# Kernel tuning notes

Hardware: AMD Instinct MI355X
Metric: run time of the kernel (lower is better)

The kernel has to match this reference:

```python
"""Two consecutive layers of a conditioned hybrid decoder trunk with parallel head groups (Hymba-style).

Each layer: adaLN-modulated pre-RMSNorm -> ONE combined input projection whose columns are split among
four token-mixer head groups (short gated conv, stick-breaking attention, MoBA block-sparse attention with
QK-norm + rotary, Conformer convolution module) -> concatenation -> ONE output projection -> gated residual;
then adaLN-modulated pre-RMSNorm -> squared-ReLU MLP -> gated residual. All mixers are causal.

Inputs:
  x          (BATCH, SEQ, D_MODEL) float32   residual stream
  c          (BATCH, D_MODEL)      float32   per-sequence conditioning vector
  positions  (BATCH, SEQ)          int32     absolute positions (rotary)
  per-layer parameters stacked on a leading DEPTH axis
Output:
  (BATCH, SEQ, D_MODEL)
"""
import math
import jax, jax.numpy as jnp
from jax import lax

D_MODEL = 1024
BATCH = 8
SEQ = 8192
DEPTH = 2

N_MIXERS = 4
GROUP_WIDTH = D_MODEL // N_MIXERS
MIX_WIDTH = N_MIXERS * GROUP_WIDTH
HEAD_DIM = 64
N_HEADS = GROUP_WIDTH // HEAD_DIM
IN_WIDTH = 11 * GROUP_WIDTH
SHORT_CONV_WIDTH = 3
CONFORMER_CONV_WIDTH = 31
SB_Q_BLOCK = 128
MOBA_BLOCK = 256
MOBA_TOPK = 3
MOBA_Q_CHUNK = 64
ROPE_THETA = 10000.0
D_FF = 4 * D_MODEL
EPS = 1e-6


def rms_norm(x, g):
    xf = x.astype(jnp.float32)
    y = xf * lax.rsqrt(jnp.mean(xf * xf, axis=-1, keepdims=True) + EPS)
    return (y * g.astype(jnp.float32)).astype(x.dtype)


def layer_norm(x, g, b):
    xf = x.astype(jnp.float32)
    mu = jnp.mean(xf, axis=-1, keepdims=True)
    var = jnp.mean(jnp.square(xf - mu), axis=-1, keepdims=True)
    y = (xf - mu) * lax.rsqrt(var + EPS)
    return (y * g.astype(jnp.float32) + b.astype(jnp.float32)).astype(x.dtype)


def causal_depthwise_conv(x, w):
    k = w.shape[0]
    ch = x.shape[-1]
    return lax.conv_general_dilated(
        x, w.astype(x.dtype)[:, None, :], window_strides=(1,), padding=[(k - 1, 0)],
        dimension_numbers=('NWC', 'WIO', 'NWC'), feature_group_count=ch)


def to_heads(t):
    b, s, _ = t.shape
    return t.reshape(b, s, N_HEADS, HEAD_DIM).transpose(0, 2, 1, 3)


def from_heads(t):
    b, h, s, d = t.shape
    return t.transpose(0, 2, 1, 3).reshape(b, s, h * d)


def apply_rope(t, positions):
    half = HEAD_DIM // 2
    inv_freq = jnp.exp(-math.log(ROPE_THETA) * jnp.arange(half, dtype=jnp.float32) / half)
    ang = positions.astype(jnp.float32)[:, None, :, None] * inv_freq
    cos, sin = jnp.cos(ang), jnp.sin(ang)
    tf = t.astype(jnp.float32)
    t1, t2 = tf[..., :half], tf[..., half:]
    return jnp.concatenate([t1 * cos - t2 * sin, t2 * cos + t1 * sin], axis=-1).astype(t.dtype)


def stick_breaking_attention(q, k, v):
    b, h, s, d = q.shape
    nq = s // SB_Q_BLOCK
    scale = 1.0 / math.sqrt(d)
    q_blocks = q.reshape(b, h, nq, SB_Q_BLOCK, d).transpose(2, 0, 1, 3, 4)
    starts = jnp.arange(nq, dtype=jnp.int32) * SB_Q_BLOCK
    kf = k.astype(jnp.float32)
    vf = v.astype(jnp.float32)
    kpos = jnp.arange(s, dtype=jnp.int32)

    def block(args):
        qi, start = args
        z = jnp.einsum('bhqd,bhkd->bhqk', qi.astype(jnp.float32), kf) * scale
        qpos = start + jnp.arange(SB_Q_BLOCK, dtype=jnp.int32)
        mask = kpos[None, :] < qpos[:, None]
        log_1mb = jnp.where(mask, jax.nn.log_sigmoid(-z), 0.0)
        suffix = lax.cumsum(log_1mb, axis=3, reverse=True) - log_1mb
        a = jnp.where(mask, jnp.exp(jax.nn.log_sigmoid(z) + suffix), 0.0)
        return jnp.einsum('bhqk,bhkd->bhqd', a, vf)

    out = lax.map(block, (q_blocks, starts))
    return out.transpose(1, 2, 0, 3, 4).reshape(b, h, s, d).astype(q.dtype)


def moba_attention(q, k, v):
    b, h, s, d = q.shape
    nb = -(-s // MOBA_BLOCK)
    pad = nb * MOBA_BLOCK - s
    kp = jnp.pad(k, ((0, 0), (0, 0), (0, pad), (0, 0)))
    vp = jnp.pad(v, ((0, 0), (0, 0), (0, pad), (0, 0)))
    k_blocks = kp.reshape(b, h, nb, MOBA_BLOCK, d)
    v_blocks = vp.reshape(b, h, nb, MOBA_BLOCK, d)
    k_mean = jnp.mean(k_blocks.astype(jnp.float32), axis=3)
    topk = min(MOBA_TOPK, nb)
    scale = 1.0 / math.sqrt(d)
    nq = s // MOBA_Q_CHUNK
    q_chunks = q.reshape(b, h, nq, MOBA_Q_CHUNK, d).transpose(2, 0, 1, 3, 4)
    starts = jnp.arange(nq, dtype=jnp.int32) * MOBA_Q_CHUNK
    bidx = jnp.arange(b)[:, None, None, None]
    hidx = jnp.arange(h)[None, :, None, None]
    block_ids = jnp.arange(nb, dtype=jnp.int32)

    def chunk(args):
        qi, start = args
        qf = qi.astype(jnp.float32)
        own = start // MOBA_BLOCK
        gate = jnp.einsum('bhqd,bhnd->bhqn', qf, k_mean)
        gate = jnp.where(block_ids < own, gate, -jnp.inf)
        _, idx = lax.top_k(gate, topk)
        sel_valid = jnp.arange(topk, dtype=jnp.int32) < own
        kg = k_blocks[bidx, hidx, idx].astype(jnp.float32)
        vg = v_blocks[bidx, hidx, idx].astype(jnp.float32)
        s_sel = jnp.einsum('bhqd,bhqnkd->bhqnk', qf, kg) * scale
        s_sel = jnp.where(sel_valid[:, None], s_sel, -jnp.inf)
        s_sel = s_sel.reshape(b, h, MOBA_Q_CHUNK, topk * MOBA_BLOCK)
        k_own = lax.dynamic_slice_in_dim(kp, own * MOBA_BLOCK, MOBA_BLOCK, axis=2).astype(jnp.float32)
        v_own = lax.dynamic_slice_in_dim(vp, own * MOBA_BLOCK, MOBA_BLOCK, axis=2).astype(jnp.float32)
        s_own = jnp.einsum('bhqd,bhkd->bhqk', qf, k_own) * scale
        qpos = start + jnp.arange(MOBA_Q_CHUNK, dtype=jnp.int32)
        kpos = own * MOBA_BLOCK + jnp.arange(MOBA_BLOCK, dtype=jnp.int32)
        s_own = jnp.where(kpos[None, :] <= qpos[:, None], s_own, -jnp.inf)
        p = jax.nn.softmax(jnp.concatenate([s_sel, s_own], axis=-1), axis=-1)
        p_sel, p_own = p[..., :topk * MOBA_BLOCK], p[..., topk * MOBA_BLOCK:]
        vg = vg.reshape(b, h, MOBA_Q_CHUNK, topk * MOBA_BLOCK, d)
        return (jnp.einsum('bhqm,bhqmd->bhqd', p_sel, vg)
                + jnp.einsum('bhqk,bhkd->bhqd', p_own, v_own))

    out = lax.map(chunk, (q_chunks, starts))
    return out.transpose(1, 2, 0, 3, 4).reshape(b, h, s, d).astype(q.dtype)


def qk_norm(t, g):
    return rms_norm(t, g)


def hybrid_layer(x, c_act, positions, w_ada, b_ada, g_norm1, w_in, w_sconv, w_cconv, b_cconv,
                 g_cln, b_cln, g_q, g_k, w_out, g_norm2, w_mlp1, w_mlp2):
    G = GROUP_WIDTH
    mod = (c_act @ w_ada + b_ada)[:, None, :]
    shift1, scale1, gate1, shift2, scale2, gate2 = jnp.split(mod, 6, axis=-1)

    hcur = rms_norm(x, g_norm1) * (1.0 + scale1) + shift1
    proj = hcur @ w_in
    sc_b, sc_c, sc_h = proj[..., 0:G], proj[..., G:2 * G], proj[..., 2 * G:3 * G]
    sb_q, sb_k, sb_v = proj[..., 3 * G:4 * G], proj[..., 4 * G:5 * G], proj[..., 5 * G:6 * G]
    mb_q, mb_k, mb_v = proj[..., 6 * G:7 * G], proj[..., 7 * G:8 * G], proj[..., 8 * G:9 * G]
    cf_a, cf_g = proj[..., 9 * G:10 * G], proj[..., 10 * G:11 * G]

    y_a = sc_b * causal_depthwise_conv(sc_c * sc_h, w_sconv)
    y_b = from_heads(stick_breaking_attention(to_heads(sb_q), to_heads(sb_k), to_heads(sb_v)))
    q = apply_rope(qk_norm(to_heads(mb_q), g_q), positions)
    k = apply_rope(qk_norm(to_heads(mb_k), g_k), positions)
    y_c = from_heads(moba_attention(q, k, to_heads(mb_v)))
    u = cf_a * jax.nn.sigmoid(cf_g)
    u = causal_depthwise_conv(u, w_cconv) + b_cconv
    y_d = jax.nn.silu(layer_norm(u, g_cln, b_cln))

    mix = jnp.concatenate([y_a, y_b, y_c, y_d], axis=-1) @ w_out
    x = x + gate1 * mix

    h2 = rms_norm(x, g_norm2) * (1.0 + scale2) + shift2
    f = jnp.square(jax.nn.relu(h2 @ w_mlp1)) @ w_mlp2
    return x + gate2 * f


def setup_inputs(seed: int = 0) -> dict:
    key = jax.random.key(seed)
    ks = jax.random.split(key, 18)
    nrm = jax.random.normal
    f32 = jnp.float32
    G = GROUP_WIDTH
    x = nrm(ks[0], (BATCH, SEQ, D_MODEL), f32)
    c = nrm(ks[1], (BATCH, D_MODEL), f32)
    offsets = jax.random.randint(ks[2], (BATCH, 1), 0, 4096, dtype=jnp.int32)
    positions = (offsets + jnp.arange(SEQ, dtype=jnp.int32)[None, :]).astype(jnp.int32)
    w_ada = nrm(ks[3], (DEPTH, D_MODEL, 6 * D_MODEL), f32) * (0.5 * D_MODEL ** -0.5)
    b_ada = 0.02 * nrm(ks[4], (DEPTH, 6 * D_MODEL), f32)
    g_norm1 = 1.0 + 0.05 * nrm(ks[5], (DEPTH, D_MODEL), f32)
    w_in = nrm(ks[6], (DEPTH, D_MODEL, IN_WIDTH), f32) * D_MODEL ** -0.5
    w_sconv = nrm(ks[7], (DEPTH, SHORT_CONV_WIDTH, G), f32) * SHORT_CONV_WIDTH ** -0.5
    w_cconv = nrm(ks[8], (DEPTH, CONFORMER_CONV_WIDTH, G), f32) * CONFORMER_CONV_WIDTH ** -0.5
    b_cconv = 0.02 * nrm(ks[9], (DEPTH, G), f32)
    g_cln = 1.0 + 0.05 * nrm(ks[10], (DEPTH, G), f32)
    b_cln = 0.02 * nrm(ks[11], (DEPTH, G), f32)
    g_q = 1.0 + 0.05 * nrm(ks[12], (DEPTH, HEAD_DIM), f32)
    g_k = 1.0 + 0.05 * nrm(ks[13], (DEPTH, HEAD_DIM), f32)
    w_out = nrm(ks[14], (DEPTH, MIX_WIDTH, D_MODEL), f32) * MIX_WIDTH ** -0.5
    g_norm2 = 1.0 + 0.05 * nrm(ks[15], (DEPTH, D_MODEL), f32)
    w_mlp1 = nrm(ks[16], (DEPTH, D_MODEL, D_FF), f32) * D_MODEL ** -0.5
    w_mlp2 = nrm(ks[17], (DEPTH, D_FF, D_MODEL), f32) * D_FF ** -0.5
    return {'x': x, 'c': c, 'positions': positions, 'w_ada': w_ada, 'b_ada': b_ada,
            'g_norm1': g_norm1, 'w_in': w_in, 'w_sconv': w_sconv, 'w_cconv': w_cconv,
            'b_cconv': b_cconv, 'g_cln': g_cln, 'b_cln': b_cln, 'g_q': g_q, 'g_k': g_k,
            'w_out': w_out, 'g_norm2': g_norm2, 'w_mlp1': w_mlp1, 'w_mlp2': w_mlp2}


def reference(x, c, positions, w_ada, b_ada, g_norm1, w_in, w_sconv, w_cconv, b_cconv,
              g_cln, b_cln, g_q, g_k, w_out, g_norm2, w_mlp1, w_mlp2):
    c_act = jax.nn.silu(c)
    for l in range(DEPTH):
        x = hybrid_layer(x, c_act, positions, w_ada[l], b_ada[l], g_norm1[l], w_in[l],
                         w_sconv[l], w_cconv[l], b_cconv[l], g_cln[l], b_cln[l],
                         g_q[l], g_k[l], w_out[l], g_norm2[l], w_mlp1[l], w_mlp2[l])
    return x
```

## Files before the change

kernel.hip:

```cpp
#include <hip/hip_runtime.h>
#include <hip/hip_cooperative_groups.h>
#include <cstdio>
#include <cstdint>
namespace cg = cooperative_groups;
namespace pg8 {
#define PG8_LAS __attribute__((address_space(3)))
typedef unsigned short bf16_t;
typedef short bf16x8 __attribute__((ext_vector_type(8)));
typedef float f32x4 __attribute__((ext_vector_type(4)));
typedef unsigned u32x4 __attribute__((ext_vector_type(4)));
constexpr int BM = 256, BK = 64, HALF = 128, HTB = HALF * BK * 2  , STAGE_BYTES = 8 * HTB, NXCD = 8, WGM = 8;

__host__ __device__ __forceinline__ int lds_byte(int r, int c) { const int st = (r >> 4) * 2 + (c >> 5), rr = r & 15, cc = c & 31, ob = rr * 64 + cc * 2; return st * 1024 + (ob ^ (((ob >> 9) & 1) << 5)); }
__host__ __device__ __forceinline__ void stage_rc(int b, int& R, int& C) { const int st = b / 1024, sb = b % 1024, swz = sb ^ (((sb >> 9) & 1) << 5); R = (st >> 1) * 16 + swz / 64; C = (st & 1) * 32 + (swz % 64) / 2; }
__host__ __device__ __forceinline__ int perm32(int rho) { const int n = rho >> 4, i = rho & 15; return 8 * (i >> 2) + 4 * n + (i & 3); }

struct Unit { int pm, pn; };
struct Gemm { const bf16_t* A; const bf16_t* Bt; int M, N, K; };

struct StaticOrder {
    int nM, nN, nwg, G, c;
    __host__ __device__ void init(int M, int N, int G_, int c_) { nM = M / BM; nN = N / BM; nwg = nM * nN; G = G_; c = c_; }
    __host__ __device__ bool next(int i, Unit& u) const {
        const long L = (long)i * G + c; if (L >= nwg) return false;
        int wgid = (int)L; { const int q = nwg / NXCD, r = nwg % NXCD, xcd = wgid % NXCD, off = wgid / NXCD; wgid = (xcd < r ? xcd * (q + 1) : r * (q + 1) + (xcd - r) * q) + off; }
        const int nig = WGM * nN, gid = wgid / nig, fm = gid * WGM, gsz = (nM - fm) < WGM ? (nM - fm) : WGM;
        u.pm = fm + ((wgid % nig) % gsz); u.pn = (wgid % nig) / gsz; return true;
    }
    __device__ __forceinline__ void a_ready(const Unit&) const {}
    __device__ __forceinline__ void done(const Unit&) const {}
};
__device__ __forceinline__ unsigned cvt_pk_bf16(float lo, float hi) { unsigned r; asm volatile("v_cvt_pk_bf16_f32 %0, %1, %2" : "=v"(r) : "v"(lo), "v"(hi)); return r; }
typedef float f32x2 __attribute__((ext_vector_type(2)));
__device__ __forceinline__ unsigned short bf16_1(float v) { return (unsigned short)(cvt_pk_bf16(v, v) & 0xffffu); }
struct EpiProj {
    static constexpr bool PERM = true, AFTER_DRAIN = false;
    bf16_t* O; int ldc; bf16_t* vt_sb; bf16_t* vt_mb;
    __device__ __forceinline__ void operator()(const f32x4 (&acc)[2][2][4][2], const Unit& u, int wr, int wc, int fr, int fq) const {
        if (u.pn == 5 || u.pn == 8) {
            bf16_t* vt = (u.pn == 5) ? vt_sb : vt_mb;
            const int b = u.pm >> 5, s0 = (u.pm & 31) * 256 + wr * 64 + fr;
#pragma unroll
            for (int bj = 0; bj < 2; ++bj)
#pragma unroll
                for (int n = 0; n < 2; ++n)
#pragma unroll
                    for (int e = 0; e < 4; ++e) {
                        const int c = 128 * bj + 32 * wc + 8 * fq + 4 * n + e;
                        bf16_t* col = vt + ((size_t)((b * 4 + (c >> 6)) * 64 + (c & 63))) * 8192 + s0;
#pragma unroll
                        for (int ai = 0; ai < 2; ++ai)
#pragma unroll
                            for (int m = 0; m < 4; ++m) col[ai * 128 + m * 16] = bf16_1(acc[ai][bj][m][n][e]);
                    }
        } else {
            const int row0 = u.pm * BM + wr * 64 + fr, col0 = u.pn * BM + wc * 32 + 8 * fq;
#pragma unroll
            for (int ai = 0; ai < 2; ++ai)
#pragma unroll
                for (int m = 0; m < 4; ++m) { bf16_t* rowp = O + (size_t)(row0 + ai * HALF + m * 16) * ldc + col0;
#pragma unroll
                    for (int bj = 0; bj < 2; ++bj) { const f32x4 v0 = acc[ai][bj][m][0], v1 = acc[ai][bj][m][1];
                        u32x4 w; w.x = cvt_pk_bf16(v0[0], v0[1]); w.y = cvt_pk_bf16(v0[2], v0[3]); w.z = cvt_pk_bf16(v1[0], v1[1]); w.w = cvt_pk_bf16(v1[2], v1[3]);
                        *(u32x4*)(rowp + bj * HALF) = w; } }
        }
    }
};
struct EpiRelu2 {
    static constexpr bool PERM = true, AFTER_DRAIN = false;
    bf16_t* O; int ldc;
    __device__ __forceinline__ void operator()(const f32x4 (&acc)[2][2][4][2], const Unit& u, int wr, int wc, int fr, int fq) const {
        const int row0 = u.pm * BM + wr * 64 + fr, col0 = u.pn * BM + wc * 32 + 8 * fq;
#pragma unroll
        for (int ai = 0; ai < 2; ++ai)
#pragma unroll
            for (int m = 0; m < 4; ++m) { bf16_t* rowp = O + (size_t)(row0 + ai * HALF + m * 16) * ldc + col0;
#pragma unroll
                for (int bj = 0; bj < 2; ++bj) { f32x4 v0 = acc[ai][bj][m][0], v1 = acc[ai][bj][m][1];
#pragma unroll
                    for (int e = 0; e < 4; ++e) { const float a0 = fmaxf(v0[e], 0.f), a1 = fmaxf(v1[e], 0.f); v0[e] = a0 * a0; v1[e] = a1 * a1; }
                    u32x4 w; w.x = cvt_pk_bf16(v0[0], v0[1]); w.y = cvt_pk_bf16(v0[2], v0[3]); w.z = cvt_pk_bf16(v1[0], v1[1]); w.w = cvt_pk_bf16(v1[2], v1[3]);
                    *(u32x4*)(rowp + bj * HALF) = w; } }
    }
};
struct EpiRes {
    static constexpr bool PERM = false, AFTER_DRAIN = false;
    const float* base; float* out; const float* gate;
    __device__ __forceinline__ void operator()(const f32x4 (&acc)[2][2][4][2], const Unit& u, int wr, int wc, int fr, int fq) const {
        const float* g = gate + (size_t)(u.pm >> 5) * 6144;
        const int col0 = u.pn * BM + wc * 32 + 4 * fq;
        f32x4 gv[2][2];
#pragma unroll
        for (int bj = 0; bj < 2; ++bj)
#pragma unroll
            for (int n = 0; n < 2; ++n) gv[bj][n] = *(const f32x4*)(g + col0 + bj * HALF + n * 16);
#pragma unroll
        for (int ai = 0; ai < 2; ++ai)
#pragma unroll
            for (int m = 0; m < 4; ++m) { const size_t off = (size_t)(u.pm * BM + ai * HALF + wr * 64 + m * 16 + fr) * 1024 + col0;
#pragma unroll
                for (int bj = 0; bj < 2; ++bj)
#pragma unroll
                    for (int n = 0; n < 2; ++n) { const f32x4 bs = *(const f32x4*)(base + off + bj * HALF + n * 16);
                        *(f32x4*)(out + off + bj * HALF + n * 16) = bs + gv[bj][n] * acc[ai][bj][m][n]; } }
    }
};
template <class Epi, class Sched, bool ALIGN_EPI = false, bool SP2 = false>
__device__ __forceinline__ void gemm_phase(PG8_LAS unsigned char* lds, const Gemm g, const Sched& S, const Epi& E, int tid_in) {
    int tid_l = tid_in; asm volatile("" : "+v"(tid_l));
    const int tid = tid_l, wid = __builtin_amdgcn_readfirstlane(tid >> 6), lane = tid & 63, wr = wid >> 2, wc = wid & 3, fr = lane & 15, fq = lane >> 4;
    const int K = g.K, nt = K / BK;
    unsigned voffA[2], voffB[2];
#pragma unroll
    for (int i = 0; i < 2; ++i) { int R, C; stage_rc(tid * 16 + i * 8192, R, C); const int Rb = Epi::PERM ? ((R & ~31) + perm32(R & 31)) : R;
        voffA[i] = (unsigned)(R * K + C) * 2u; voffB[i] = (unsigned)(Rb * K + C) * 2u; }
    const size_t kstep = (size_t)(BK * 2);
    const size_t hstep = (size_t)HALF * K * 2;
    const size_t tstep = 2 * hstep;
    const unsigned ldsw = (unsigned)wid * 1024u;
    const int aoff = lds_byte(wr * 64 + fr, fq * 8), boff = lds_byte(wc * 32 + fr, fq * 8);
#define PG8_SA(b, h) (((b) * 2 + (h)) * HTB)
#define PG8_SB(b, h) ((4 + (b) * 2 + (h)) * HTB)
#define PG8_STAGE(bufoff, gbase, voff) do { _Pragma("unroll") for (int _i = 0; _i < 2; ++_i) \
        __builtin_amdgcn_global_load_lds((const unsigned*)((const char*)(gbase) + (voff)[_i]), (PG8_LAS unsigned*)(lds + (bufoff) + ldsw + _i * 8192), 16, 0, 0); } while (0)
#define PG8_LDA(dst, b, h) do { _Pragma("unroll") for (int m = 0; m < 4; ++m) _Pragma("unroll") for (int k = 0; k < 2; ++k) dst[m][k] = *(const PG8_LAS bf16x8*)(lds + PG8_SA(b, h) + aoff + m * 2048 + k * 1024); } while (0)
#define PG8_LDB(dst, b, h) do { _Pragma("unroll") for (int n = 0; n < 2; ++n) _Pragma("unroll") for (int k = 0; k < 2; ++k) dst[n][k] = *(const PG8_LAS bf16x8*)(lds + PG8_SB(b, h) + boff + n * 2048 + k * 1024); } while (0)
#define PG8_MMA(ai, bj, At, Bt) do { __builtin_amdgcn_s_setprio(1); _Pragma("unroll") for (int m = 0; m < 4; ++m) _Pragma("unroll") for (int n = 0; n < 2; ++n) _Pragma("unroll") for (int k = 0; k < 2; ++k) \
        acc[ai][bj][m][n] = __builtin_amdgcn_mfma_f32_16x16x32_bf16(Bt[n][k], At[m][k], acc[ai][bj][m][n], 0, 0, 0); __builtin_amdgcn_s_setprio(0); } while (0)
#define PG8_WAIT_V(n) asm volatile("s_waitcnt vmcnt(" #n ")" ::: "memory")
#define PG8_WAIT_L(n) asm volatile("s_waitcnt lgkmcnt(" #n ")" ::: "memory")
#define PG8_BAR __builtin_amdgcn_s_barrier()
#define PG8_SCHED __builtin_amdgcn_sched_barrier(0)
    Unit cur, nxt; int ui = 0;
    if (!S.next(0, cur)) return;
    f32x4 acc[2][2][4][2];
#pragma unroll
    for (int a = 0; a < 2; ++a)
// ... 65 lines not shown
            for (int b = 0; b < 2; ++b)
#pragma unroll
                for (int m = 0; m < 4; ++m)
#pragma unroll
                    for (int n = 0; n < 2; ++n) acc[a][b][m][n] = (f32x4){0.f, 0.f, 0.f, 0.f};
        cur = nxt; cA = nA; cB = nB; ++ui;
        if constexpr (ALIGN_EPI) { if (wr == 1) PG8_BAR; }
    }
    PG8_WAIT_V(0);
    if constexpr (!ALIGN_EPI) { if (wr == 0) PG8_BAR; }
    PG8_BAR;
    if constexpr (Epi::AFTER_DRAIN) { E.fused(acc, cur, wr, wc, fr, fq, lds, wid, lane); S.done(cur); }
#undef PG8_SA
#undef PG8_SB
#undef PG8_STAGE
#undef PG8_LDA
#undef PG8_LDB
#undef PG8_MMA
#undef PG8_WAIT_V
#undef PG8_WAIT_L
#undef PG8_BAR
#undef PG8_SCHED
}
}

constexpr int NB = 8, SEQ = 8192, DM = 1024, MTOK = NB * SEQ, INW = 2816, FF = 4096, NWAVES = 8;
constexpr size_t MiB = 1u << 20;
constexpr size_t WS_CTL = 1 * MiB, CTL_ZERO_BYTES = 16384;
constexpr size_t WS_MOD = 0, WS_KMEAN = 512 * 1024;
constexpr size_t WS_WIN = 2 * MiB, WS_WOUT = 14 * MiB, WS_W1 = 18 * MiB, WS_W2 = 34 * MiB;
constexpr size_t WS_VTSB = 50 * MiB, WS_VTMB = 82 * MiB;
constexpr size_t WS_XN = 128 * MiB, WS_Y = 256 * MiB, WS_PROJ = 384 * MiB;
constexpr size_t WS_POUT = WS_XN;
constexpr size_t WS_PML = 896 * MiB, WS_QM = 904 * MiB, WS_SQ = 906 * MiB, WS_END = 908 * MiB;
constexpr int LDS_BYTES = 135168;
constexpr int N_PHASES = 21;

typedef unsigned short bf16;
typedef short bf16x8 __attribute__((ext_vector_type(8)));
typedef float f32x4 __attribute__((ext_vector_type(4)));
typedef float f32x2 __attribute__((ext_vector_type(2)));
typedef float f32x16 __attribute__((ext_vector_type(16)));
typedef unsigned u32x4 __attribute__((ext_vector_type(4)));
typedef unsigned u32x2 __attribute__((ext_vector_type(2)));
typedef __bf16 bf16x2_t __attribute__((ext_vector_type(2)));
#define LAS __attribute__((address_space(3)))
__device__ __forceinline__ unsigned pk2(float lo, float hi) { f32x2 v = {lo, hi}; bf16x2_t b = __builtin_convertvector(v, bf16x2_t); return __builtin_bit_cast(unsigned, b); }
__device__ __forceinline__ float bflo(unsigned w) { return __uint_as_float(w << 16); }
__device__ __forceinline__ float bfhi(unsigned w) { return __uint_as_float(w & 0xffff0000u); }
__device__ __forceinline__ void unpack8(const u32x4 w, float (&f)[8]) {
    f[0] = bflo(w.x); f[1] = bfhi(w.x); f[2] = bflo(w.y); f[3] = bfhi(w.y); f[4] = bflo(w.z); f[5] = bfhi(w.z); f[6] = bflo(w.w); f[7] = bfhi(w.w); }
__device__ __forceinline__ u32x4 pack8(const float (&f)[8]) { u32x4 w; w.x = pk2(f[0], f[1]); w.y = pk2(f[2], f[3]); w.z = pk2(f[4], f[5]); w.w = pk2(f[6], f[7]); return w; }
__device__ __forceinline__ float wave_sum(float v) {
#pragma unroll
    for (int o = 1; o < 64; o <<= 1) v += __shfl_xor(v, o);
    return v;
}
__device__ __forceinline__ float ex2(float x) { return __builtin_amdgcn_exp2f(x); }
__device__ __forceinline__ float lg2(float x) { return __builtin_amdgcn_logf(x); }

struct Args { const float* in[18]; float* out; unsigned char* ws; int ph_lo, ph_hi; };

__device__ __forceinline__ void p0_transpose_item(const float* W, int K, int N, bf16* WT, LAS float* scr, int item, int lane) {
    const int nblk = N / 32, kb = item / nblk, nb = item % nblk, k0 = 64 * kb, n0 = 32 * nb;
#pragma unroll 8
    for (int i = 0; i < 32; ++i) { const int kk = 2 * i + (lane >> 5); scr[kk * 33 + (lane & 31)] = W[(size_t)(k0 + kk) * N + n0 + (lane & 31)]; }
    asm volatile("s_waitcnt lgkmcnt(0)" ::: "memory");
    const int c = lane & 7;
#pragma unroll
// ... 18 lines not shown
#pragma unroll
            for (int b = 0; b < 8; ++b) acc[b] = 0.f;
            for (int k = wave * 128; k < wave * 128 + 128; k += 4) {
                const float w0 = W[(size_t)k * 6144], w1 = W[(size_t)(k + 1) * 6144], w2 = W[(size_t)(k + 2) * 6144], w3 = W[(size_t)(k + 3) * 6144];
#pragma unroll
                for (int b = 0; b < 8; ++b) { const f32x4 cv = *(const f32x4*)(cact + b * 1024 + k); acc[b] += cv.x * w0 + cv.y * w1 + cv.z * w2 + cv.w * w3; }
            }
#pragma unroll
            for (int b = 0; b < 8; ++b) red[(wave * 8 + b) * 64 + lane] = acc[b];
            __syncthreads();
            { const int b = tid >> 6, j = tid & 63; float s = 0.f;
#pragma unroll
              for (int w = 0; w < 8; ++w) s += red[(w * 8 + b) * 64 + j];
              mod[(size_t)(l * 8 + b) * 6144 + cgp * 64 + j] = s + b_ada[l * 6144 + cgp * 64 + j]; }
            __syncthreads();
        }
        __syncthreads();
    }
    {
        LAS float* scr = (LAS float*)((LAS unsigned char*)lds + wave * 16384);
        const int gw = bx * NWAVES + wave, NGW = G * NWAVES;
        constexpr int I_IN = (DM / 64) * (INW / 32), I_OUT = (DM / 64) * (DM / 32), I_1 = (DM / 64) * (FF / 32), I_2 = (FF / 64) * (DM / 32);
        constexpr int PER_L = I_IN + I_OUT + I_1 + I_2;
        for (int it = gw; it < 2 * PER_L; it += NGW) {
            const int l = it / PER_L; int r = it % PER_L;
            if (r < I_IN) { p0_transpose_item(a.in[6] + (size_t)l * DM * INW, DM, INW, (bf16*)(a.ws + WS_WIN) + (size_t)l * INW * DM, scr, r, lane); continue; } r -= I_IN;
            if (r < I_OUT) { p0_transpose_item(a.in[14] + (size_t)l * DM * DM, DM, DM, (bf16*)(a.ws + WS_WOUT) + (size_t)l * DM * DM, scr, r, lane); continue; } r -= I_OUT;
            if (r < I_1) { p0_transpose_item(a.in[16] + (size_t)l * DM * FF, DM, FF, (bf16*)(a.ws + WS_W1) + (size_t)l * FF * DM, scr, r, lane); continue; } r -= I_1;
            p0_transpose_item(a.in[17] + (size_t)l * FF * DM, FF, DM, (bf16*)(a.ws + WS_W2) + (size_t)l * DM * FF, scr, r, lane);
        }
    }
}

__device__ __forceinline__ void norm_phase(const float* x, bf16* xn, const float* g, const float* mod_l, int shift_chunk, int gw, int NGW, int lane) {
    for (int r0 = gw * 32; r0 < MTOK; r0 += NGW * 32) {
        const float* mb = mod_l + (size_t)(r0 >> 13) * 6144 + shift_chunk * 1024;
        f32x4 gs[4], sh[4];
#pragma unroll
        for (int j = 0; j < 4; ++j) { const int c = 4 * lane + 256 * j; const f32x4 g4 = *(const f32x4*)(g + c), sc = *(const f32x4*)(mb + 1024 + c); sh[j] = *(const f32x4*)(mb + c); gs[j] = g4 * (1.f + sc); }
#pragma unroll 2
        for (int i = 0; i < 32; ++i) {
            const float* xr = x + (size_t)(r0 + i) * DM + 4 * lane;
            f32x4 v[4]; float ss = 0.f;
#pragma unroll
            for (int j = 0; j < 4; ++j) { v[j] = *(const f32x4*)(xr + 256 * j); ss += (v[j].x * v[j].x + v[j].y * v[j].y) + (v[j].z * v[j].z + v[j].w * v[j].w); }
            const float rstd = rsqrtf(wave_sum(ss) * (1.f / DM) + 1e-6f);
            bf16* orow = xn + (size_t)(r0 + i) * DM + 4 * lane;
#pragma unroll
            for (int j = 0; j < 4; ++j) { const f32x4 o = v[j] * rstd * gs[j] + sh[j]; u32x2 w; w.x = pk2(o.x, o.y); w.y = pk2(o.z, o.w); *(u32x2*)(orow + 256 * j) = w; }
        }
    }
}

__device__ __forceinline__ void sc_item(const bf16* proj, bf16* Y, const float* wsc, int item, int tid) {
    const int cgp = tid & 31, ts = tid >> 5;
    float w[3][8];
#pragma unroll
    for (int k = 0; k < 3; ++k)
#pragma unroll
        for (int e = 0; e < 8; ++e) w[k][e] = wsc[k * 256 + cgp * 8 + e];
    const int r0 = item * 64;
#pragma unroll
    for (int p = 0; p < 4; ++p) {
        const int row = r0 + p * 16 + ts, t = row & (SEQ - 1);
        const bf16* pr = proj + (size_t)row * INW + cgp * 8;
        const u32x4 Bv = *(const u32x4*)pr;
        float acc[8];
#pragma unroll
        for (int e = 0; e < 8; ++e) acc[e] = 0.f;
#pragma unroll
        for (int k = 0; k < 3; ++k) { const int dt = 2 - k;
            if (t - dt >= 0) { const bf16* q = pr - (size_t)dt * INW; const u32x4 Cv = *(const u32x4*)(q + 256), Hv = *(const u32x4*)(q + 512); float c[8], h[8]; unpack8(Cv, c); unpack8(Hv, h);
#pragma unroll
                for (int e = 0; e < 8; ++e) acc[e] += w[k][e] * (c[e] * h[e]); } }
        float bb[8]; unpack8(Bv, bb);
#pragma unroll
        for (int e = 0; e < 8; ++e) bb[e] *= acc[e];
        *(u32x4*)(Y + (size_t)row * DM + cgp * 8) = pack8(bb);
    }
}

__device__ __forceinline__ void cf_item(const bf16* proj, bf16* Y, const float* wcc, const float* bcc, const float* gcl, const float* bcl, unsigned char* lds, int item, int tid, int lane, int wave) {
    float* U = (float*)lds;
    float* CO = (float*)(lds + 62 * 256 * 4);
// ... 376 lines not shown
            const unsigned tg = og / nx;
            if (og + 1u == (tg + 1u) * nx) xb_add(&bar[XB_TOPGEN], 1u);
            else XB_SPIN(xb_ld(&bar[XB_TOPGEN]) == tg, bar);
            __builtin_amdgcn_fence(__ATOMIC_ACQUIRE, "agent");
            xb_add(&bar[XB_XGEN(b.x)], 1u);
            asm volatile("s_waitcnt vmcnt(0)" ::: "memory");
        } else {
            XB_SPIN(xb_ld(&bar[XB_XGEN(b.x)]) == gen, bar);
            __builtin_amdgcn_fence(__ATOMIC_ACQUIRE, "agent");
            asm volatile("s_waitcnt vmcnt(0)" ::: "memory");
        }
    }
    __syncthreads();
}
#ifndef MK_PER_PHASE
#define MK_PER_PHASE 0
#endif
__global__ void __launch_bounds__(NWAVES * 64, 2) hybrid_fwd(Args a) {
    extern __shared__ __attribute__((aligned(16))) unsigned char lds[];
    cg::grid_group grid = cg::this_grid();
    const int G0 = gridDim.x, bx0 = blockIdx.x;
    volatile LAS unsigned* MISC = (volatile LAS unsigned*)((LAS unsigned char*)lds + 131072);
    if (threadIdx.x < 32) MISC[threadIdx.x] = 0u;
    __syncthreads();
    const int wave0 = __builtin_amdgcn_readfirstlane((int)threadIdx.x >> 6);
#define PHASE_IDS int lane = (int)__builtin_amdgcn_mbcnt_hi(~0u, __builtin_amdgcn_mbcnt_lo(~0u, 0u)); asm volatile("" : "+v"(lane)); int bx = bx0, G = G0; asm volatile("" : "+s"(bx), "+s"(G));   \
    const int wave = wave0; const int tid = wave * 64 + lane; const int gw = bx * NWAVES + wave, NGW = G * NWAVES; const int vcu = (G % 8 == 0) ? (bx % 8) * (G / 8) + bx / 8 : bx; (void)tid; (void)gw; (void)NGW; (void)vcu;
    XcdBarrier bar = xcd_barrier_post((unsigned*)(a.ws + WS_CTL), MISC + 8, threadIdx.x == 0);
    unsigned char* ws = a.ws;
    float* mod = (float*)(ws + WS_MOD);
    float* kmean = (float*)(ws + WS_KMEAN);
    bf16* XN = (bf16*)(ws + WS_XN); bf16* Yb = (bf16*)(ws + WS_Y); bf16* PROJ = (bf16*)(ws + WS_PROJ); bf16* HB = (bf16*)(ws + WS_PROJ);
    bf16* VTSB = (bf16*)(ws + WS_VTSB); bf16* VTMB = (bf16*)(ws + WS_VTMB);
    bf16* POUT = (bf16*)(ws + WS_POUT); f32x2* PML = (f32x2*)(ws + WS_PML); unsigned* QM = (unsigned*)(ws + WS_QM); unsigned long long* SQ = (unsigned long long*)(ws + WS_SQ);
    const int lo = a.ph_lo, hi_ = a.ph_hi; (void)lo; (void)hi_;
#if MK_PER_PHASE
#define IN(k) (lo <= (k) && (k) < hi_)
#define SEAM(k) do { if (IN(k) && IN((k) + 1)) grid.sync(); } while (0)
#else
#define IN(k) true
#define SEAM(k) do { unsigned ln_ = __builtin_amdgcn_mbcnt_hi(~0u, __builtin_amdgcn_mbcnt_lo(~0u, 0u)); asm volatile("" : "+v"(ln_)); const bool t0_ = (wave0 == 0) && (ln_ == 0u); xcd_barrier(bar, t0_); } while (0)
#endif

#ifndef NO_P0
    if (IN(0)) { PHASE_IDS p0_prologue(a, lds, tid, lane, wave, bx, G); }
#endif
    grid.sync();
    for (int l = 0; l < 2; ++l) {
        const int pb = 1 + 10 * l;
        const float* mod_l = mod + (size_t)l * 8 * 6144;
        const float* xin = (l == 0) ? a.in[0] : a.out;
        if (IN(pb + 0)) { PHASE_IDS norm_phase(xin, XN, a.in[5] + l * DM, mod_l, 0, gw, NGW, lane); }
        SEAM(pb + 0);
        if (IN(pb + 1)) { PHASE_IDS
            pg8::Gemm g{XN, (const bf16*)(ws + WS_WIN) + (size_t)l * INW * DM, MTOK, INW, DM}; pg8::StaticOrder S; S.init(MTOK, INW, G, bx);
            pg8::EpiProj E{PROJ, INW, VTSB, VTMB};
#ifndef NO_G1
            pg8::gemm_phase<pg8::EpiProj, pg8::StaticOrder, true, true>((PG8_LAS unsigned char*)lds, g, S, E, tid);
#endif
        }
        SEAM(pb + 1);
        if (IN(pb + 2)) { PHASE_IDS
#ifndef NO_PREP
            for (int it = bx; it < 256; it += G) prep_item(PROJ, (const int*)a.in[2], a.in[12] + l * 64, a.in[13] + l * 64, kmean, lds, it, tid);
#endif
#ifndef NO_CF
            for (int it = bx; it < MTOK / 32; it += G) cf_item(PROJ, Yb, a.in[8] + l * 31 * 256, a.in[9] + l * 256, a.in[10] + l * 256, a.in[11] + l * 256, lds, it, tid, lane, wave);
#endif
#ifndef NO_SC
            for (int it = bx; it < MTOK / 64; it += G) sc_item(PROJ, Yb, a.in[7] + l * 3 * 256, it, tid);
#endif
#ifndef NO_SB
            for (int it = vcu * NWAVES + wave; it < 32 * 256; it += NGW) sb_item(PROJ, VTSB, Yb, it >> 8, it & 255, lane);
#endif
        }
        SEAM(pb + 2);
        if (IN(pb + 3)) { PHASE_IDS
#ifndef NO_MOBA
            for (int it = vcu * NWAVES + wave; it < 32 * 128; it += NGW) moba_select(PROJ, kmean, QM, SQ, it >> 7, it & 127, lane);
#endif
        }
        SEAM(pb + 3);
        if (IN(pb + 4)) { PHASE_IDS
#ifndef NO_MOBA
            for (int wi = vcu * NWAVES + wave; wi < 32 * 64; wi += NGW) moba_past(PROJ, VTMB, QM, SQ, POUT, PML, wi >> 6, wi & 63, lane);
#endif
        }
        SEAM(pb + 4);
        if (IN(pb + 5)) { PHASE_IDS
#ifndef NO_MOBA
            for (int it = vcu * NWAVES + wave; it < 32 * 256; it += NGW) moba_own(PROJ, VTMB, POUT, PML, Yb, it >> 8, it & 255, lane);
#endif
        }
        SEAM(pb + 5);
        if (IN(pb + 6)) { PHASE_IDS
            pg8::Gemm g{Yb, (const bf16*)(ws + WS_WOUT) + (size_t)l * DM * DM, MTOK, DM, DM}; pg8::StaticOrder S; S.init(MTOK, DM, G, bx);
            pg8::EpiRes E{xin, a.out, mod_l + 2 * 1024};
#ifndef NO_G2
            pg8::gemm_phase<pg8::EpiRes, pg8::StaticOrder, true, true>((PG8_LAS unsigned char*)lds, g, S, E, tid);
#endif
        }
        SEAM(pb + 6);
        if (IN(pb + 7)) { PHASE_IDS norm_phase(a.out, XN, a.in[15] + l * DM, mod_l, 3, gw, NGW, lane); }
        SEAM(pb + 7);
        if (IN(pb + 8)) { PHASE_IDS
            pg8::Gemm g{XN, (const bf16*)(ws + WS_W1) + (size_t)l * FF * DM, MTOK, FF, DM}; pg8::StaticOrder S; S.init(MTOK, FF, G, bx);
            pg8::EpiRelu2 E{HB, FF};
#ifndef NO_G3
            pg8::gemm_phase<pg8::EpiRelu2, pg8::StaticOrder, true, true>((PG8_LAS unsigned char*)lds, g, S, E, tid);
#endif
        }
        SEAM(pb + 8);
        if (IN(pb + 9)) { PHASE_IDS
            pg8::Gemm g{HB, (const bf16*)(ws + WS_W2) + (size_t)l * DM * FF, MTOK, DM, FF}; pg8::StaticOrder S; S.init(MTOK, DM, G, bx);
            pg8::EpiRes E{a.out, a.out, mod_l + 5 * 1024};
#ifndef NO_G4
            pg8::gemm_phase<pg8::EpiRes, pg8::StaticOrder, true, true>((PG8_LAS unsigned char*)lds, g, S, E, tid);
#endif
        }
        SEAM(pb + 9);
    }
#undef IN
#undef SEAM
}

extern "C" void kernel_launch(void* const* d_in, const int* in_sizes, int n_in, void* d_out, int out_size, void* d_ws, size_t ws_size, hipStream_t stream) {
    static int grid = 0;
    if (grid == 0) {
        if (n_in != 18 || out_size != MTOK * DM || ws_size < WS_END) { fprintf(stderr, "kernel_launch: unexpected shapes (n_in %d out %d ws %zu)\n", n_in, out_size, ws_size); grid = -1; return; }
        int dev = 0, cus = 0, per_cu = 0;
        hipGetDevice(&dev); hipDeviceGetAttribute(&cus, hipDeviceAttributeMultiprocessorCount, dev);
        if (hipFuncSetAttribute((const void*)hybrid_fwd, hipFuncAttributeMaxDynamicSharedMemorySize, LDS_BYTES) != hipSuccess) { fprintf(stderr, "kernel_launch: hipFuncSetAttribute failed\n"); grid = -1; return; }
        if (hipOccupancyMaxActiveBlocksPerMultiprocessor(&per_cu, (const void*)hybrid_fwd, NWAVES * 64, LDS_BYTES) != hipSuccess || per_cu < 1) { fprintf(stderr, "kernel_launch: occupancy query says %d\n", per_cu); per_cu = 1; }
        (void)hipGetLastError();
        grid = cus * per_cu;
    }
    if (grid < 0) return;
    if (hipMemsetAsync((char*)d_ws + WS_CTL, 0, CTL_ZERO_BYTES, stream) != hipSuccess) { fprintf(stderr, "kernel_launch: memset failed\n"); return; }
    Args a{};
    for (int i = 0; i < 18; ++i) a.in[i] = (const float*)d_in[i];
    a.out = (float*)d_out; a.ws = (unsigned char*)d_ws;
#if MK_PER_PHASE
    for (int p = 0; p < N_PHASES; ++p) { a.ph_lo = p; a.ph_hi = p + 1; void* args[] = {&a};
        hipError_t e = hipLaunchCooperativeKernel((const void*)hybrid_fwd, dim3(grid), dim3(NWAVES * 64), args, LDS_BYTES, stream);
        if (e != hipSuccess) { fprintf(stderr, "cooperative launch failed (phase %d): %s (grid %d)\n", p, hipGetErrorString(e), grid); break; } }
#else
    a.ph_lo = 0; a.ph_hi = N_PHASES; void* args[] = {&a};
    hipError_t e = hipLaunchCooperativeKernel((const void*)hybrid_fwd, dim3(grid), dim3(NWAVES * 64), args, LDS_BYTES, stream);
    if (e != hipSuccess) fprintf(stderr, "cooperative launch failed: %s (grid %d)\n", hipGetErrorString(e), grid);
#endif
}
```

Before: 4.864 ms.

## Fuse adaLN RMSNorm into residual GEMM epilogues and fold shift into projection bias

Removes the standalone norm phases. Each residual GEMM epilogue now also writes the gain-scaled bf16 input for the next GEMM and accumulates per-row sum of squares with atomics. The following GEMM epilogue applies the rsqrt row scale and a precomputed per-batch bias (shift times W), which is built once up front. This cuts three grid syncs and a full re-read of the fp32 residual per norm. In exchange it adds atomics, a small extra GEMV phase, and a slight numerical change because normalization is applied after the matmul rather than before bf16 quantization.

```diff
diff --git a/kernel.hip b/kernel.hip
--- a/kernel.hip
+++ b/kernel.hip
@@ -35,8 +35,18 @@
 __device__ __forceinline__ unsigned short bf16_1(float v) { return (unsigned short)(cvt_pk_bf16(v, v) & 0xffffu); }
 struct EpiProj {
     static constexpr bool PERM = true, AFTER_DRAIN = false;
-    bf16_t* O; int ldc; bf16_t* vt_sb; bf16_t* vt_mb;
+    bf16_t* O; int ldc; bf16_t* vt_sb; bf16_t* vt_mb; const float* rowss; const float* bias2;
     __device__ __forceinline__ void operator()(const f32x4 (&acc)[2][2][4][2], const Unit& u, int wr, int wc, int fr, int fq) const {
+        const float* bb = bias2 + (size_t)(u.pm >> 5) * ldc + u.pn * BM + wc * 32 + 8 * fq;
+        f32x4 bv[2][2]; float rs[2][4];
+#pragma unroll
+        for (int bj = 0; bj < 2; ++bj)
+#pragma unroll
+            for (int n = 0; n < 2; ++n) bv[bj][n] = *(const f32x4*)(bb + bj * HALF + 4 * n);
+#pragma unroll
+        for (int ai = 0; ai < 2; ++ai)
+#pragma unroll
+            for (int m = 0; m < 4; ++m) rs[ai][m] = rsqrtf(rowss[u.pm * BM + ai * HALF + wr * 64 + m * 16 + fr] * (1.f / 1024.f) + 1e-6f);
         if (u.pn == 5 || u.pn == 8) {
             bf16_t* vt = (u.pn == 5) ? vt_sb : vt_mb;
             const int b = u.pm >> 5, s0 = (u.pm & 31) * 256 + wr * 64 + fr;
@@ -51,7 +61,7 @@
 #pragma unroll
                         for (int ai = 0; ai < 2; ++ai)
 #pragma unroll
-                            for (int m = 0; m < 4; ++m) col[ai * 128 + m * 16] = bf16_1(acc[ai][bj][m][n][e]);
+                            for (int m = 0; m < 4; ++m) col[ai * 128 + m * 16] = bf16_1(acc[ai][bj][m][n][e] * rs[ai][m] + bv[bj][n][e]);
                     }
         } else {
             const int row0 = u.pm * BM + wr * 64 + fr, col0 = u.pn * BM + wc * 32 + 8 * fq;
@@ -60,7 +70,7 @@
 #pragma unroll
                 for (int m = 0; m < 4; ++m) { bf16_t* rowp = O + (size_t)(row0 + ai * HALF + m * 16) * ldc + col0;
 #pragma unroll
-                    for (int bj = 0; bj < 2; ++bj) { const f32x4 v0 = acc[ai][bj][m][0], v1 = acc[ai][bj][m][1];
+                    for (int bj = 0; bj < 2; ++bj) { const f32x4 v0 = acc[ai][bj][m][0] * rs[ai][m] + bv[bj][0], v1 = acc[ai][bj][m][1] * rs[ai][m] + bv[bj][1];
                         u32x4 w; w.x = cvt_pk_bf16(v0[0], v0[1]); w.y = cvt_pk_bf16(v0[2], v0[3]); w.z = cvt_pk_bf16(v1[0], v1[1]); w.w = cvt_pk_bf16(v1[2], v1[3]);
                         *(u32x4*)(rowp + bj * HALF) = w; } }
         }
@@ -68,15 +78,21 @@
 };
 struct EpiRelu2 {
     static constexpr bool PERM = true, AFTER_DRAIN = false;
-    bf16_t* O; int ldc;
+    bf16_t* O; int ldc; const float* rowss; const float* bias2;
     __device__ __forceinline__ void operator()(const f32x4 (&acc)[2][2][4][2], const Unit& u, int wr, int wc, int fr, int fq) const {
         const int row0 = u.pm * BM + wr * 64 + fr, col0 = u.pn * BM + wc * 32 + 8 * fq;
+        const float* bb = bias2 + (size_t)(u.pm >> 5) * ldc + col0;
+        f32x4 bv[2][2];
+#pragma unroll
+        for (int bj = 0; bj < 2; ++bj)
+#pragma unroll
+            for (int n = 0; n < 2; ++n) bv[bj][n] = *(const f32x4*)(bb + bj * HALF + 4 * n);
 #pragma unroll
         for (int ai = 0; ai < 2; ++ai)
 #pragma unroll
-            for (int m = 0; m < 4; ++m) { bf16_t* rowp = O + (size_t)(row0 + ai * HALF + m * 16) * ldc + col0;
-#pragma unroll
-                for (int bj = 0; bj < 2; ++bj) { f32x4 v0 = acc[ai][bj][m][0], v1 = acc[ai][bj][m][1];
+            for (int m = 0; m < 4; ++m) { bf16_t* rowp = O + (size_t)(row0 + ai * HALF + m * 16) * ldc + col0; const float rs = rsqrtf(rowss[row0 + ai * HALF + m * 16] * (1.f / 1024.f) + 1e-6f);
+#pragma unroll
+                for (int bj = 0; bj < 2; ++bj) { f32x4 v0 = acc[ai][bj][m][0] * rs + bv[bj][0], v1 = acc[ai][bj][m][1] * rs + bv[bj][1];
 #pragma unroll
                     for (int e = 0; e < 4; ++e) { const float a0 = fmaxf(v0[e], 0.f), a1 = fmaxf(v1[e], 0.f); v0[e] = a0 * a0; v1[e] = a1 * a1; }
                     u32x4 w; w.x = cvt_pk_bf16(v0[0], v0[1]); w.y = cvt_pk_bf16(v0[2], v0[3]); w.z = cvt_pk_bf16(v1[0], v1[1]); w.w = cvt_pk_bf16(v1[2], v1[3]);
@@ -84,25 +100,32 @@
     }
 };
 struct EpiRes {
-    static constexpr bool PERM = false, AFTER_DRAIN = false;
-    const float* base; float* out; const float* gate;
+    static constexpr bool PERM = true, AFTER_DRAIN = false;
+    const float* base; float* out; const float* gate; bf16_t* xn; float* rowss; const float* gnext; const float* scnext;
     __device__ __forceinline__ void operator()(const f32x4 (&acc)[2][2][4][2], const Unit& u, int wr, int wc, int fr, int fq) const {
         const float* g = gate + (size_t)(u.pm >> 5) * 6144;
-        const int col0 = u.pn * BM + wc * 32 + 4 * fq;
-        f32x4 gv[2][2];
+        const int col0 = u.pn * BM + wc * 32 + 8 * fq;
+        f32x4 gv[2][2], gs[2][2];
 #pragma unroll
         for (int bj = 0; bj < 2; ++bj)
 #pragma unroll
-            for (int n = 0; n < 2; ++n) gv[bj][n] = *(const f32x4*)(g + col0 + bj * HALF + n * 16);
+            for (int n = 0; n < 2; ++n) { gv[bj][n] = *(const f32x4*)(g + col0 + bj * HALF + n * 4);
+                if (xn) gs[bj][n] = *(const f32x4*)(gnext + col0 + bj * HALF + n * 4) * (1.f + *(const f32x4*)(scnext + (size_t)(u.pm >> 5) * 6144 + col0 + bj * HALF + n * 4));
+                else gs[bj][n] = (f32x4){0.f, 0.f, 0.f, 0.f}; }
 #pragma unroll
         for (int ai = 0; ai < 2; ++ai)
 #pragma unroll
-            for (int m = 0; m < 4; ++m) { const size_t off = (size_t)(u.pm * BM + ai * HALF + wr * 64 + m * 16 + fr) * 1024 + col0;
-#pragma unroll
-                for (int bj = 0; bj < 2; ++bj)
-#pragma unroll
-                    for (int n = 0; n < 2; ++n) { const f32x4 bs = *(const f32x4*)(base + off + bj * HALF + n * 16);
-                        *(f32x4*)(out + off + bj * HALF + n * 16) = bs + gv[bj][n] * acc[ai][bj][m][n]; } }
+            for (int m = 0; m < 4; ++m) { const int row = u.pm * BM + ai * HALF + wr * 64 + m * 16 + fr; const size_t off = (size_t)row * 1024 + col0; float ss = 0.f;
+#pragma unroll
+                for (int bj = 0; bj < 2; ++bj) {
+                    const f32x4 b0 = *(const f32x4*)(base + off + bj * HALF), b1 = *(const f32x4*)(base + off + bj * HALF + 4);
+                    const f32x4 o0 = b0 + gv[bj][0] * acc[ai][bj][m][0], o1 = b1 + gv[bj][1] * acc[ai][bj][m][1];
+                    *(f32x4*)(out + off + bj * HALF) = o0; *(f32x4*)(out + off + bj * HALF + 4) = o1;
+                    if (xn) { const f32x4 y0 = o0 * gs[bj][0], y1 = o1 * gs[bj][1];
+                        u32x4 w; w.x = cvt_pk_bf16(y0[0], y0[1]); w.y = cvt_pk_bf16(y0[2], y0[3]); w.z = cvt_pk_bf16(y1[0], y1[1]); w.w = cvt_pk_bf16(y1[2], y1[3]);
+                        *(u32x4*)(xn + off + bj * HALF) = w;
+                        ss += ((o0[0] * o0[0] + o0[1] * o0[1]) + (o0[2] * o0[2] + o0[3] * o0[3])) + ((o1[0] * o1[0] + o1[1] * o1[1]) + (o1[2] * o1[2] + o1[3] * o1[3])); } }
+                if (xn) { ss += __shfl_xor(ss, 16); ss += __shfl_xor(ss, 32); if (fq == 0) atomicAdd(rowss + row, ss); } }
     }
 };
 template <class Epi, class Sched, bool ALIGN_EPI = false, bool SP2 = false>
@@ -234,9 +257,10 @@
 constexpr size_t WS_VTSB = 50 * MiB, WS_VTMB = 82 * MiB;
 constexpr size_t WS_XN = 128 * MiB, WS_Y = 256 * MiB, WS_PROJ = 384 * MiB;
 constexpr size_t WS_POUT = WS_XN;
-constexpr size_t WS_PML = 896 * MiB, WS_QM = 904 * MiB, WS_SQ = 906 * MiB, WS_END = 908 * MiB;
+constexpr size_t WS_PML = 896 * MiB, WS_QM = 904 * MiB, WS_SQ = 906 * MiB, WS_ROWSS = 908 * MiB, WS_BIAS2 = 909 * MiB, WS_END = 910 * MiB;
 constexpr int LDS_BYTES = 135168;
-constexpr int N_PHASES = 21;
+constexpr int N_PHASES = 18;
+constexpr int BIAS2_L = 8 * INW + 8 * FF;
 
 typedef unsigned short bf16;
 typedef short bf16x8 __attribute__((ext_vector_type(8)));
@@ -321,24 +345,41 @@
     }
 }
 
-__device__ __forceinline__ void norm_phase(const float* x, bf16* xn, const float* g, const float* mod_l, int shift_chunk, int gw, int NGW, int lane) {
+__device__ __forceinline__ void norm_phase0(const float* x, bf16* xn, float* rowss, const float* g, const float* mod_l, int shift_chunk, int gw, int NGW, int lane) {
     for (int r0 = gw * 32; r0 < MTOK; r0 += NGW * 32) {
         const float* mb = mod_l + (size_t)(r0 >> 13) * 6144 + shift_chunk * 1024;
-        f32x4 gs[4], sh[4];
-#pragma unroll
-        for (int j = 0; j < 4; ++j) { const int c = 4 * lane + 256 * j; const f32x4 g4 = *(const f32x4*)(g + c), sc = *(const f32x4*)(mb + 1024 + c); sh[j] = *(const f32x4*)(mb + c); gs[j] = g4 * (1.f + sc); }
+        f32x4 gs[4];
+#pragma unroll
+        for (int j = 0; j < 4; ++j) { const int c = 4 * lane + 256 * j; const f32x4 g4 = *(const f32x4*)(g + c), sc = *(const f32x4*)(mb + 1024 + c); gs[j] = g4 * (1.f + sc); }
 #pragma unroll 2
         for (int i = 0; i < 32; ++i) {
             const float* xr = x + (size_t)(r0 + i) * DM + 4 * lane;
             f32x4 v[4]; float ss = 0.f;
 #pragma unroll
             for (int j = 0; j < 4; ++j) { v[j] = *(const f32x4*)(xr + 256 * j); ss += (v[j].x * v[j].x + v[j].y * v[j].y) + (v[j].z * v[j].z + v[j].w * v[j].w); }
-            const float rstd = rsqrtf(wave_sum(ss) * (1.f / DM) + 1e-6f);
+            const float tot = wave_sum(ss); if (lane == 0) rowss[r0 + i] = tot;
             bf16* orow = xn + (size_t)(r0 + i) * DM + 4 * lane;
 #pragma unroll
-            for (int j = 0; j < 4; ++j) { const f32x4 o = v[j] * rstd * gs[j] + sh[j]; u32x2 w; w.x = pk2(o.x, o.y); w.y = pk2(o.z, o.w); *(u32x2*)(orow + 256 * j) = w; }
-        }
-    }
+            for (int j = 0; j < 4; ++j) { const f32x4 o = v[j] * gs[j]; u32x2 w; w.x = pk2(o.x, o.y); w.y = pk2(o.z, o.w); *(u32x2*)(orow + 256 * j) = w; }
+        }
+    }
+}
+
+__device__ __forceinline__ void bias2_item(const bf16* WT, const float* shift  , float* outp  , int N, int n, int lane) {
+    const bf16* wr = WT + (size_t)n * DM + 8 * lane;
+    float w[16]; { float t[8]; unpack8(*(const u32x4*)wr, t);
+#pragma unroll
+        for (int e = 0; e < 8; ++e) w[e] = t[e];
+        unpack8(*(const u32x4*)(wr + 512), t);
+#pragma unroll
+        for (int e = 0; e < 8; ++e) w[8 + e] = t[e]; }
+#pragma unroll
+    for (int b = 0; b < 8; ++b) { const float* sp = shift + (size_t)b * 6144 + 8 * lane;
+        const f32x4 s0 = *(const f32x4*)sp, s1 = *(const f32x4*)(sp + 4), s2 = *(const f32x4*)(sp + 512), s3 = *(const f32x4*)(sp + 516);
+        float acc = (s0.x * w[0] + s0.y * w[1]) + (s0.z * w[2] + s0.w * w[3]) + (s1.x * w[4] + s1.y * w[5]) + (s1.z * w[6] + s1.w * w[7])
+                  + (s2.x * w[8] + s2.y * w[9]) + (s2.z * w[10] + s2.w * w[11]) + (s3.x * w[12] + s3.y * w[13]) + (s3.z * w[14] + s3.w * w[15]);
+        acc = wave_sum(acc);
+        if (lane == 0) outp[(size_t)b * N + n] = acc; }
 }
 
 __device__ __forceinline__ void sc_item(const bf16* proj, bf16* Y, const float* wsc, int item, int tid) {
@@ -781,6 +822,7 @@
     float* kmean = (float*)(ws + WS_KMEAN);
     bf16* XN = (bf16*)(ws + WS_XN); bf16* Yb = (bf16*)(ws + WS_Y); bf16* PROJ = (bf16*)(ws + WS_PROJ); bf16* HB = (bf16*)(ws + WS_PROJ);
     bf16* VTSB = (bf16*)(ws + WS_VTSB); bf16* VTMB = (bf16*)(ws + WS_VTMB);
+    float* ROWSS = (float*)(ws + WS_ROWSS); float* BIAS2 = (float*)(ws + WS_BIAS2);
     bf16* POUT = (bf16*)(ws + WS_POUT); f32x2* PML = (f32x2*)(ws + WS_PML); unsigned* QM = (unsigned*)(ws + WS_QM); unsigned long long* SQ = (unsigned long long*)(ws + WS_SQ);
     const int lo = a.ph_lo, hi_ = a.ph_hi; (void)lo; (void)hi_;
 #if MK_PER_PHASE
@@ -792,21 +834,27 @@
 #endif
 
 #ifndef NO_P0
-    if (IN(0)) { PHASE_IDS p0_prologue(a, lds, tid, lane, wave, bx, G); }
+    if (IN(0)) { PHASE_IDS for (int i = bx * 512 + tid; i < 3 * MTOK; i += G * 512) ROWSS[MTOK + i] = 0.f;
+        p0_prologue(a, lds, tid, lane, wave, bx, G); }
 #endif
     grid.sync();
     for (int l = 0; l < 2; ++l) {
-        const int pb = 1 + 10 * l;
+        const int pb = 1 + 9 * l - (l ? 1 : 0);
         const float* mod_l = mod + (size_t)l * 8 * 6144;
         const float* xin = (l == 0) ? a.in[0] : a.out;
-        if (IN(pb + 0)) { PHASE_IDS norm_phase(xin, XN, a.in[5] + l * DM, mod_l, 0, gw, NGW, lane); }
-        SEAM(pb + 0);
+        float* bias_in = BIAS2 + (size_t)l * BIAS2_L; float* bias_m1 = bias_in + 8 * INW;
+        if (l == 0) {
+            if (IN(pb + 0)) { PHASE_IDS
+                for (int it = gw; it < 2 * (INW + FF); it += NGW) { const int ll = it / (INW + FF), r = it % (INW + FF); const float* md = mod + (size_t)ll * 8 * 6144; float* bi = BIAS2 + (size_t)ll * BIAS2_L;
+                    if (r < INW) bias2_item((const bf16*)(ws + WS_WIN) + (size_t)ll * INW * DM, md, bi, INW, r, lane);
+                    else bias2_item((const bf16*)(ws + WS_W1) + (size_t)ll * FF * DM, md + 3 * 1024, bi + 8 * INW, FF, r - INW, lane); }
+                norm_phase0(xin, XN, ROWSS, a.in[5], mod_l, 0, gw, NGW, lane); }
+            SEAM(pb + 0);
+        }
         if (IN(pb + 1)) { PHASE_IDS
             pg8::Gemm g{XN, (const bf16*)(ws + WS_WIN) + (size_t)l * INW * DM, MTOK, INW, DM}; pg8::StaticOrder S; S.init(MTOK, INW, G, bx);
-            pg8::EpiProj E{PROJ, INW, VTSB, VTMB};
-#ifndef NO_G1
+            pg8::EpiProj E{PROJ, INW, VTSB, VTMB, ROWSS + (size_t)(2 * l) * MTOK, bias_in};
             pg8::gemm_phase<pg8::EpiProj, pg8::StaticOrder, true, true>((PG8_LAS unsigned char*)lds, g, S, E, tid);
-#endif
         }
         SEAM(pb + 1);
         if (IN(pb + 2)) { PHASE_IDS
@@ -844,30 +892,22 @@
         SEAM(pb + 5);
         if (IN(pb + 6)) { PHASE_IDS
             pg8::Gemm g{Yb, (const bf16*)(ws + WS_WOUT) + (size_t)l * DM * DM, MTOK, DM, DM}; pg8::StaticOrder S; S.init(MTOK, DM, G, bx);
-            pg8::EpiRes E{xin, a.out, mod_l + 2 * 1024};
-#ifndef NO_G2
+            pg8::EpiRes E{xin, a.out, mod_l + 2 * 1024, XN, ROWSS + (size_t)(2 * l + 1) * MTOK, a.in[15] + l * DM, mod_l + 4 * 1024};
             pg8::gemm_phase<pg8::EpiRes, pg8::StaticOrder, true, true>((PG8_LAS unsigned char*)lds, g, S, E, tid);
-#endif
         }
         SEAM(pb + 6);
-        if (IN(pb + 7)) { PHASE_IDS norm_phase(a.out, XN, a.in[15] + l * DM, mod_l, 3, gw, NGW, lane); }
+        if (IN(pb + 7)) { PHASE_IDS
+            pg8::Gemm g{XN, (const bf16*)(ws + WS_W1) + (size_t)l * FF * DM, MTOK, FF, DM}; pg8::StaticOrder S; S.init(MTOK, FF, G, bx);
+            pg8::EpiRelu2 E{HB, FF, ROWSS + (size_t)(2 * l + 1) * MTOK, bias_m1};
+            pg8::gemm_phase<pg8::EpiRelu2, pg8::StaticOrder, true, true>((PG8_LAS unsigned char*)lds, g, S, E, tid);
+        }
         SEAM(pb + 7);
         if (IN(pb + 8)) { PHASE_IDS
-            pg8::Gemm g{XN, (const bf16*)(ws + WS_W1) + (size_t)l * FF * DM, MTOK, FF, DM}; pg8::StaticOrder S; S.init(MTOK, FF, G, bx);
-            pg8::EpiRelu2 E{HB, FF};
-#ifndef NO_G3
-            pg8::gemm_phase<pg8::EpiRelu2, pg8::StaticOrder, true, true>((PG8_LAS unsigned char*)lds, g, S, E, tid);
-#endif
-        }
-        SEAM(pb + 8);
-        if (IN(pb + 9)) { PHASE_IDS
             pg8::Gemm g{HB, (const bf16*)(ws + WS_W2) + (size_t)l * DM * FF, MTOK, DM, FF}; pg8::StaticOrder S; S.init(MTOK, DM, G, bx);
-            pg8::EpiRes E{a.out, a.out, mod_l + 5 * 1024};
-#ifndef NO_G4
+            pg8::EpiRes E{a.out, a.out, mod_l + 5 * 1024, (l == 0) ? XN : (bf16*)nullptr, ROWSS + (size_t)2 * MTOK, a.in[5] + DM, mod + (size_t)8 * 6144 + 1 * 1024};
             pg8::gemm_phase<pg8::EpiRes, pg8::StaticOrder, true, true>((PG8_LAS unsigned char*)lds, g, S, E, tid);
-#endif
-        }
-        SEAM(pb + 9);
+        }
+        if (l == 0) SEAM(pb + 8);
     }
 #undef IN
 #undef SEAM
```

After: 4.763 ms. 1.02x faster.
